# Kernel tuning notes

Hardware: AMD Instinct MI355X
Metric: run time of the kernel (lower is better)

Reference implementation:

```python
"""Hybrid bidirectional encoder block (1 layer) with parallel gated token-mixer branches.

Inputs:  x (BATCH, SEQ, D_MODEL) float32 plus per-layer parameters stacked on a leading DEPTH axis.
Output:  (BATCH, SEQ, D_MODEL) = final RMSNorm of the residual stream.

Per layer:
  h = RMSNorm(x)
  one combined input projection of h -> columns partitioned into
     mixer A (grid GQA): q (8 heads), k, v (2 kv heads), SiLU gate path (1024)
     mixer B (dilated sliding-window attention): q, k, v for 3 head groups of 4 heads,
              SiLU gate path (512)
     two per-channel merge-gate logits (D_MODEL each, one per branch)
  A: per-head RMS-normalised q/k, 2-D axial rotary (row/col of a GRID_W-wide grid),
     bidirectional dense attention swept in 128-query blocks.
  B: partial rotary (theta 5e5, first quarter of head dims); each head group g uses a
     (window, dilation) pair and attends to keys at offsets 0, +-d, +-2d, ... +-window/2
     (keys gathered by stride); group outputs per head slot are combined with weights
     proportional to their softmax denominators.
  each branch output * SiLU(gate path) -> branch projection to D_MODEL
  merged = sigmoid(gA) * branchA + sigmoid(gB) * branchB -> output projection -> residual add
"""
import jax, jax.numpy as jnp
from jax import lax
import numpy as np

D_MODEL = 2048
BATCH = 4
SEQ = 2048
DEPTH = 1

HEAD_DIM = 128
GRID_W = 64
NORM_EPS = 1e-6
Q_BLOCK = 128

A_Q_HEADS = 8
A_KV_HEADS = 2
A_WIDTH = A_Q_HEADS * HEAD_DIM
A_KV_WIDTH = A_KV_HEADS * HEAD_DIM
AXIAL_THETA = 10000.0

B_PATTERNS = ((128, 1), (512, 4), (2048, 16))
B_GROUPS = len(B_PATTERNS)
B_HEADS_PER_GROUP = 4
B_WIDTH = B_HEADS_PER_GROUP * HEAD_DIM
PARTIAL_ROPE_DIM = HEAD_DIM // 4
ROPE_THETA = 500000.0

IN_SIZES = (A_WIDTH, A_KV_WIDTH, A_KV_WIDTH, A_WIDTH,
            B_GROUPS * B_WIDTH, B_GROUPS * B_WIDTH, B_GROUPS * B_WIDTH, B_WIDTH,
            D_MODEL, D_MODEL)
IN_COLS = sum(IN_SIZES)


def rms_norm(x, g):
    xf = x.astype(jnp.float32)
    y = xf * lax.rsqrt(jnp.mean(xf * xf, axis=-1, keepdims=True) + NORM_EPS)
    return (y * g.astype(jnp.float32)).astype(x.dtype)


def rope_angles(pos, dim, theta):
    expo = jnp.arange(0, dim, 2, dtype=jnp.float32) / dim
    inv_freq = 1.0 / jnp.power(jnp.asarray(theta, jnp.float32), expo)
    ang = pos.astype(jnp.float32)[:, None] * inv_freq[None, :]
    return jnp.cos(ang), jnp.sin(ang)


def apply_rotary(x, cos, sin):
    x1, x2 = jnp.split(x, 2, axis=-1)
    c = cos[None, :, None, :].astype(x.dtype)
    s = sin[None, :, None, :].astype(x.dtype)
    return jnp.concatenate([x1 * c - x2 * s, x1 * s + x2 * c], axis=-1)


def axial_rotary(x, row_id, col_id):
    half = HEAD_DIM // 2
    cr, sr = rope_angles(row_id, half, AXIAL_THETA)
    cc, sc = rope_angles(col_id, half, AXIAL_THETA)
    return jnp.concatenate([apply_rotary(x[..., :half], cr, sr),
                            apply_rotary(x[..., half:], cc, sc)], axis=-1)


def partial_rotary(x, pos):
    c, s = rope_angles(pos, PARTIAL_ROPE_DIM, ROPE_THETA)
    return jnp.concatenate([apply_rotary(x[..., :PARTIAL_ROPE_DIM], c, s),
                            x[..., PARTIAL_ROPE_DIM:]], axis=-1)


def grid_gqa_attention(q, k, v):
    B, S, Hq, D = q.shape
    G = Hq // A_KV_HEADS
    nb = S // Q_BLOCK
    scale = D ** -0.5
    qb = q.reshape(B, nb, Q_BLOCK, A_KV_HEADS, G, D).transpose(1, 0, 2, 3, 4, 5)

    def block(q_blk):
        s = jnp.einsum('bqhgd,bkhd->bhgqk', q_blk, k).astype(jnp.float32) * scale
        p = jax.nn.softmax(s, axis=-1).astype(v.dtype)
        return jnp.einsum('bhgqk,bkhd->bqhgd', p, v)

    o = lax.map(block, qb)
    return o.transpose(1, 0, 2, 3, 4, 5).reshape(B, S, Hq * D)


def dilated_band_attention(q, k, v, dilation, half):
    """Keys at offsets k*dilation, |k| <= half, around each query (self included).
    q/k/v (B,S,H,D) -> output (B,S,H,D), log-denominator (B,S,H) float32."""
    B, S, H, D = q.shape
    L = S // dilation
    C = half
    nblk = -(-L // C)
    Lp = nblk * C
    scale = D ** -0.5

    def by_stride(t):
        return t.reshape(B, L, dilation, H, D).transpose(0, 2, 1, 3, 4)

    qr, kr, vr = by_stride(q), by_stride(k), by_stride(v)
    qr = jnp.pad(qr, ((0, 0), (0, 0), (0, Lp - L), (0, 0), (0, 0)))
    kv_pad = ((0, 0), (0, 0), (C, Lp - L + C), (0, 0), (0, 0))
    kp = jnp.pad(kr, kv_pad).reshape(B, dilation, nblk + 2, C, H, D)
    vp = jnp.pad(vr, kv_pad).reshape(B, dilation, nblk + 2, C, H, D)

    def band(t):
        return jnp.concatenate([t[:, :, :-2], t[:, :, 1:-1], t[:, :, 2:]], axis=3)

    kband, vband = band(kp), band(vp)
    qb = qr.reshape(B, dilation, nblk, C, H, D)

    qi = jnp.arange(C)[:, None]
    kj = jnp.arange(3 * C)[None, :]
    rel = kj - C - qi
    kpos = jnp.arange(nblk)[:, None, None] * C + kj[None] - C
    valid = (jnp.abs(rel) <= half)[None] & (kpos >= 0) & (kpos < L)

    s = jnp.einsum('brnqhe,brnkhe->brnhqk', qb, kband).astype(jnp.float32) * scale
    s = jnp.where(valid[None, None, :, None], s, -1e30)
    m = jnp.max(s, axis=-1, keepdims=True)
    p = jnp.exp(s - m)
    l = jnp.sum(p, axis=-1)
    o = jnp.einsum('brnhqk,brnkhe->brnqhe', p.astype(v.dtype), vband)
    o = o / l.transpose(0, 1, 2, 4, 3)[..., None].astype(o.dtype)
    lse = (m[..., 0] + jnp.log(l)).transpose(0, 1, 2, 4, 3)

    o = o.reshape(B, dilation, Lp, H, D)[:, :, :L].transpose(0, 2, 1, 3, 4).reshape(B, S, H, D)
    lse = lse.reshape(B, dilation, Lp, H)[:, :, :L].transpose(0, 2, 1, 3).reshape(B, S, H)
    return o, lse


def setup_inputs(seed: int = 0) -> dict:
    key = jax.random.key(seed)
    ks = jax.random.split(key, 10)
    f32 = jnp.float32
    x = jax.random.normal(ks[0], (BATCH, SEQ, D_MODEL), f32)
    norm_gain = 1.0 + 0.02 * jax.random.normal(ks[1], (DEPTH, D_MODEL), f32)
    w_in = jax.random.normal(ks[2], (DEPTH, D_MODEL, IN_COLS), f32) * D_MODEL ** -0.5
    q_norm_gain = 1.0 + 0.02 * jax.random.normal(ks[3], (DEPTH, HEAD_DIM), f32)
    k_norm_gain = 1.0 + 0.02 * jax.random.normal(ks[4], (DEPTH, HEAD_DIM), f32)
    merge_gate_bias = 0.01 * jax.random.normal(ks[5], (DEPTH, 2, D_MODEL), f32)
    w_branch_a = jax.random.normal(ks[6], (DEPTH, A_WIDTH, D_MODEL), f32) * A_WIDTH ** -0.5
    w_branch_b = jax.random.normal(ks[7], (DEPTH, B_WIDTH, D_MODEL), f32) * B_WIDTH ** -0.5
    w_out = jax.random.normal(ks[8], (DEPTH, D_MODEL, D_MODEL), f32) * D_MODEL ** -0.5
    final_norm_gain = 1.0 + 0.02 * jax.random.normal(ks[9], (D_MODEL,), f32)
    return {"x": x, "norm_gain": norm_gain, "w_in": w_in, "q_norm_gain": q_norm_gain,
            "k_norm_gain": k_norm_gain, "merge_gate_bias": merge_gate_bias,
            "w_branch_a": w_branch_a, "w_branch_b": w_branch_b, "w_out": w_out,
            "final_norm_gain": final_norm_gain}


def reference(x, norm_gain, w_in, q_norm_gain, k_norm_gain, merge_gate_bias,
              w_branch_a, w_branch_b, w_out, final_norm_gain):
    B, S, _ = x.shape
    rows = S // GRID_W
    row_grid, col_grid = jnp.meshgrid(jnp.arange(rows, dtype=jnp.int32),
                                      jnp.arange(GRID_W, dtype=jnp.int32), indexing='ij')
    row_id, col_id = row_grid.reshape(-1), col_grid.reshape(-1)
    pos = jnp.arange(S, dtype=jnp.int32)
    split_at = [int(c) for c in np.cumsum(IN_SIZES)[:-1]]

    for l in range(DEPTH):
        h = rms_norm(x, norm_gain[l])
        proj = jnp.einsum('bsd,dc->bsc', h, w_in[l])
        qa, ka, va, ga, qb, kb, vb, gb, za, zb = jnp.split(proj, split_at, axis=-1)

        qa = axial_rotary(rms_norm(qa.reshape(B, S, A_Q_HEADS, HEAD_DIM), q_norm_gain[l]), row_id, col_id)
        ka = axial_rotary(rms_norm(ka.reshape(B, S, A_KV_HEADS, HEAD_DIM), k_norm_gain[l]), row_id, col_id)
        va = va.reshape(B, S, A_KV_HEADS, HEAD_DIM)
        ya = grid_gqa_attention(qa, ka, va) * jax.nn.silu(ga)
        pa = jnp.einsum('bsc,cd->bsd', ya, w_branch_a[l])

        nh = B_GROUPS * B_HEADS_PER_GROUP
        qb = partial_rotary(qb.reshape(B, S, nh, HEAD_DIM), pos).reshape(B, S, B_GROUPS, B_HEADS_PER_GROUP, HEAD_DIM)
        kb = partial_rotary(kb.reshape(B, S, nh, HEAD_DIM), pos).reshape(B, S, B_GROUPS, B_HEADS_PER_GROUP, HEAD_DIM)
        vb = vb.reshape(B, S, B_GROUPS, B_HEADS_PER_GROUP, HEAD_DIM)
        outs, lses = [], []
        for g, (window, dilation) in enumerate(B_PATTERNS):
            o_g, lse_g = dilated_band_attention(qb[:, :, g], kb[:, :, g], vb[:, :, g],
                                                dilation, window // (2 * dilation))
            outs.append(o_g)
            lses.append(lse_g)
        wts = jax.nn.softmax(jnp.stack(lses, axis=0), axis=0)
        ob = jnp.sum(wts[..., None].astype(x.dtype) * jnp.stack(outs, axis=0), axis=0)
        yb = ob.reshape(B, S, B_WIDTH) * jax.nn.silu(gb)
        pb = jnp.einsum('bsc,cd->bsd', yb, w_branch_b[l])

        merged = (jax.nn.sigmoid(za + merge_gate_bias[l, 0]) * pa
                  + jax.nn.sigmoid(zb + merge_gate_bias[l, 1]) * pb)
        x = x + jnp.einsum('bsd,de->bse', merged, w_out[l])

    return rms_norm(x, final_norm_gain)
```

## Files before the change

### kernel.hip

```cpp
#include <hip/hip_runtime.h>
#include <cstdio>
#include <cstdint>
#include <cmath>
__device__ __forceinline__ int fresh_lane() { int l; asm volatile("v_mbcnt_lo_u32_b32 %0, -1, 0\n\tv_mbcnt_hi_u32_b32 %0, -1, %0" : "=v"(l)); return l; }
namespace pg8 {
#define PG8_LAS __attribute__((address_space(3)))
typedef unsigned short bf16_t;
typedef short bf16x8 __attribute__((ext_vector_type(8)));
typedef float f32x4 __attribute__((ext_vector_type(4)));
typedef unsigned u32x4 __attribute__((ext_vector_type(4)));
typedef int v4i_t __attribute__((ext_vector_type(4)));
constexpr int BM = 256, BK = 64, HALF = 128, HTB = HALF * BK * 2  , STAGE_BYTES = 8 * HTB, NXCD = 8;

__host__ __device__ __forceinline__ int lds_byte(int r, int c) { const int st = (r >> 4) * 2 + (c >> 5), rr = r & 15, cc = c & 31, ob = rr * 64 + cc * 2; return st * 1024 + (ob ^ (((ob >> 9) & 1) << 5)); }
__host__ __device__ __forceinline__ void stage_rc(int b, int& R, int& C) { const int st = b / 1024, sb = b % 1024, swz = sb ^ (((sb >> 9) & 1) << 5); R = (st >> 1) * 16 + swz / 64; C = (st & 1) * 32 + (swz % 64) / 2; }
__host__ __device__ __forceinline__ int perm32(int rho) { const int n = rho >> 4, i = rho & 15; return 8 * (i >> 2) + 4 * n + (i & 3); }

struct Unit { int pm, pn; };
struct Gemm { const bf16_t* A; const bf16_t* Bt; int M, N, K; };

struct StaticOrder {
    int nM, nN, nwg, G, c, WGM;
    __host__ __device__ void init(int M, int N, int G_, int c_, int wgm = 4) { nM = M / BM; nN = N / BM; nwg = nM * nN; G = G_; c = c_; WGM = wgm; }
    __host__ __device__ bool next(int i, Unit& u) const { const long L = (long)i * G + c; if (L >= nwg) return false; unit_of((int)L, u); return true; }
    __host__ __device__ bool unit_of(int L, Unit& u) const {
        int wgid = L; { const int q = nwg / NXCD, r = nwg % NXCD, xcd = wgid % NXCD, off = wgid / NXCD; wgid = (xcd < r ? xcd * (q + 1) : r * (q + 1) + (xcd - r) * q) + off; }
        const int nig = WGM * nN, gid = wgid / nig, fm = gid * WGM, gsz = (nM - fm) < WGM ? (nM - fm) : WGM;
        u.pm = fm + ((wgid % nig) % gsz); u.pn = (wgid % nig) / gsz; return true;
    }
    __device__ __forceinline__ void a_ready(const Unit&) const {}
    __device__ __forceinline__ void done(const Unit&) const {}
};


typedef float f32x2_cv __attribute__((ext_vector_type(2))); typedef __bf16 bf16x2_cv __attribute__((ext_vector_type(2)));
__device__ __forceinline__ unsigned cvt_pk_bf16(float lo, float hi) { const f32x2_cv v = {lo, hi}; return __builtin_bit_cast(unsigned, __builtin_convertvector(v, bf16x2_cv)); }
typedef float f32x2 __attribute__((ext_vector_type(2)));

template <bool F8> struct EpiIn {
    static constexpr bool PERM = false, AFTER_DRAIN = false, FP8 = F8, INIT_ACC = false; static constexpr int HOOK_T = -1;
    bf16_t* O; int ldc; const float* cosa; const float* sina; const float* cosp; const float* sinp; const float* qg; const float* kg; const float* bias; bf16_t* SA; bf16_t* SB; PG8_LAS float* red; float eps; float sc;
    __device__ __forceinline__ static unsigned long long pk4(const f32x4 v) { return (unsigned long long)cvt_pk_bf16(v[0], v[1]) | ((unsigned long long)cvt_pk_bf16(v[2], v[3]) << 32); }
    __device__ __forceinline__ void operator()(const f32x4 (&acc)[2][2][4][2], const Unit& u, int wr, int wc, int fr_, int fq_) const {
        (void)fr_; (void)fq_; const int ln_ = fresh_lane(), fr = ln_ & 15, fq = ln_ >> 4;
        const int pn = F8 ? (u.pn < 14 ? u.pn : u.pn + 16) : u.pn + 14; const int row0 = u.pm * BM + wr * 64 + fr;
        if (pn < 5) {
#pragma unroll
            for (int ai = 0; ai < 2; ++ai)
#pragma unroll
                for (int m = 0; m < 4; ++m)
#pragma unroll
                    for (int bj = 0; bj < 2; ++bj) { const f32x4 v0 = (acc[ai][bj][m][0] * sc), v1 = (acc[ai][bj][m][1] * sc);
                        float ss = (v0[0] * v0[0] + v0[1] * v0[1]) + (v0[2] * v0[2] + v0[3] * v0[3]) + (v1[0] * v1[0] + v1[1] * v1[1]) + (v1[2] * v1[2] + v1[3] * v1[3]);
                        ss += __shfl_xor(ss, 16); ss += __shfl_xor(ss, 32);
                        if (fq == 0) red[(ai * HALF + wr * 64 + m * 16 + fr) * 8 + bj * 4 + wc] = ss; }
            asm volatile("s_waitcnt lgkmcnt(0)" ::: "memory"); __builtin_amdgcn_s_barrier(); asm volatile("" ::: "memory");
            const int half = wc >> 1, i0 = 16 * (wc & 1) + 4 * fq;
            const float* g = (pn < 4) ? qg : kg;
            const f32x4 g0 = *(const f32x4*)(g + 64 * half + i0), g1 = *(const f32x4*)(g + 64 * half + 32 + i0);
#pragma unroll
            for (int ai = 0; ai < 2; ++ai)
#pragma unroll
                for (int m = 0; m < 4; ++m) { const int row = row0 + ai * HALF + m * 16, sq = row & 2047, pos = half ? (sq & 63) : (sq >> 6);
                    const f32x4 c = *(const f32x4*)(cosa + pos * 32 + i0), sn = *(const f32x4*)(sina + pos * 32 + i0);
#pragma unroll
                    for (int bj = 0; bj < 2; ++bj) { const f32x4 pr = *(const PG8_LAS f32x4*)(red + (ai * HALF + wr * 64 + m * 16 + fr) * 8 + bj * 4);
                        const float rs = rsqrtf(((pr[0] + pr[1]) + (pr[2] + pr[3])) * (1.f / 128.f) + eps);
                        const f32x4 y0 = (acc[ai][bj][m][0] * sc) * rs * g0, y1 = (acc[ai][bj][m][1] * sc) * rs * g1;
                        const f32x4 lo = y0 * c - y1 * sn, hi = y0 * sn + y1 * c;
                        bf16_t* p = O + (size_t)row * ldc + pn * BM + bj * HALF + 64 * half + i0;
                        *(unsigned long long*)p = pk4(lo); *(unsigned long long*)(p + 32) = pk4(hi); } }
        } else if (pn >= 10 && pn < 22 && wc == 0) {
            const int i0 = 4 * fq;
#pragma unroll
            for (int ai = 0; ai < 2; ++ai)
#pragma unroll
                for (int m = 0; m < 4; ++m) { const int row = row0 + ai * HALF + m * 16, sq = row & 2047;
                    const f32x4 c = *(const f32x4*)(cosp + sq * 16 + i0), sn = *(const f32x4*)(sinp + sq * 16 + i0);
#pragma unroll
                    for (int bj = 0; bj < 2; ++bj) { const f32x4 y0 = (acc[ai][bj][m][0] * sc), y1 = (acc[ai][bj][m][1] * sc);
                        const f32x4 lo = y0 * c - y1 * sn, hi = y0 * sn + y1 * c;
                        bf16_t* p = O + (size_t)row * ldc + pn * BM + bj * HALF + i0;
                        *(unsigned long long*)p = pk4(lo); *(unsigned long long*)(p + 16) = pk4(hi); } }
        } else if (pn >= 30) {
            const int gq = pn - 30;
            const float* bs = bias + gq * HALF + wc * 32 + 8 * fq;
            const f32x4 a0 = *(const f32x4*)bs, a1 = *(const f32x4*)(bs + 4), b0 = *(const f32x4*)(bs + 2048), b1 = *(const f32x4*)(bs + 2048 + 4);
            const size_t fo = ((((size_t)(u.pm * 8 + (gq >> 1)) * 8 + (wr * 4 + wc)) * 16 + (gq & 1) * 4) * 64 + (fq * 16 + fr)) * 8;
#pragma unroll
            for (int ai = 0; ai < 2; ++ai)
#pragma unroll
                for (int m = 0; m < 4; ++m) { const f32x4 za0 = (acc[ai][0][m][0] * sc) + a0, za1 = (acc[ai][0][m][1] * sc) + a1, zb0 = (acc[ai][1][m][0] * sc) + b0, zb1 = (acc[ai][1][m][1] * sc) + b1;
                    float rr[8], ss[8];
#pragma unroll
                    for (int e = 0; e < 4; ++e) { const float ea0 = 1.f + __builtin_amdgcn_exp2f(za0[e] * -1.4426950408889634f), ea1 = 1.f + __builtin_amdgcn_exp2f(za1[e] * -1.4426950408889634f);
                        const float eb0 = 1.f + __builtin_amdgcn_exp2f(zb0[e] * -1.4426950408889634f), eb1 = 1.f + __builtin_amdgcn_exp2f(zb1[e] * -1.4426950408889634f);
                        rr[e] = eb0 * __builtin_amdgcn_rcpf(ea0); rr[4 + e] = eb1 * __builtin_amdgcn_rcpf(ea1); ss[e] = __builtin_amdgcn_rcpf(eb0); ss[4 + e] = __builtin_amdgcn_rcpf(eb1); }
                    u32x4 w; w.x = cvt_pk_bf16(rr[0], rr[1]); w.y = cvt_pk_bf16(rr[2], rr[3]); w.z = cvt_pk_bf16(rr[4], rr[5]); w.w = cvt_pk_bf16(rr[6], rr[7]);
                    __builtin_nontemporal_store(w, (u32x4*)(SA + fo + (ai * 8 + m) * 512));
                    w.x = cvt_pk_bf16(ss[0], ss[1]); w.y = cvt_pk_bf16(ss[2], ss[3]); w.z = cvt_pk_bf16(ss[4], ss[5]); w.w = cvt_pk_bf16(ss[6], ss[7]);
                    __builtin_nontemporal_store(w, (u32x4*)(SB + fo + (ai * 8 + m) * 512)); }
        } else {
            const bool act = (pn >= 6 && pn < 10) || pn == 28 || pn == 29;
            const int col0 = pn * BM + wc * 32 + 8 * fq;
#pragma unroll
            for (int ai = 0; ai < 2; ++ai)
#pragma unroll
                for (int m = 0; m < 4; ++m) { bf16_t* rowp = O + (size_t)(row0 + ai * HALF + m * 16) * ldc + col0;
#pragma unroll
                    for (int bj = 0; bj < 2; ++bj) { f32x4 v0 = (acc[ai][bj][m][0] * sc), v1 = (acc[ai][bj][m][1] * sc);
                        if (act) {
#pragma unroll
// ... 203 lines not shown
        if constexpr (ALIGN_EPI) { if (wr == 1) PG8_BAR; }
    }
    PG8_WAIT_V(0);
    if constexpr (!ALIGN_EPI) { if (wr == 0) PG8_BAR; }
    PG8_BAR;
    if constexpr (Epi::AFTER_DRAIN) { E.fused(acc, cur, wr, wc, fr, fq, lds, wid, lane); S.done(cur); }
#undef PG8_SA
#undef PG8_SB
#undef PG8_STAGE
#undef PG8_LDA
#undef PG8_LDB
#undef PG8_MMA
#undef PG8_CAT
#undef PG8_WAIT_V
#undef PG8_WAIT_L
#undef PG8_BAR
#undef PG8_SCHED
}
}

namespace att {
using bf16 = unsigned short;
constexpr int   D = 128, NW = 8, QBLK = 32, KVBLK = 64;
constexpr float SCALE = 0.088388347648318440f;
constexpr float THR = 8.f;
constexpr int SDEPTH = 2;
constexpr int LDQ = 7680, LDK = 7680;
constexpr int LDY = 1536;
constexpr size_t SHM_V = KVBLK * D * 2, SHM_K = KVBLK * D * 2, SHM_ATTN = 2 * SHM_V + 2 * SHM_K + NW * 64 * 4;
__device__ __forceinline__ float bf2f_(bf16 h) { return __uint_as_float(((unsigned)h) << 16); }
__device__ __forceinline__ bf16 f2bf_(float f) { unsigned u = __float_as_uint(f); return (bf16)((u + 0x7fffu + ((u >> 16) & 1u)) >> 16); }
using bf16x8 = __attribute__((ext_vector_type(8))) short;
using s16x4  = __attribute__((ext_vector_type(4))) short;
using f32x16 = __attribute__((ext_vector_type(16))) float;
using f32x8  = __attribute__((ext_vector_type(8))) float;
using u32x4  = __attribute__((ext_vector_type(4))) unsigned;
using f32x4_ = __attribute__((ext_vector_type(4))) float;
#define KSWZ(row, colB) ((row) * 256 + ((colB) ^ (((row) & 7) << 4)))
#define SBAR() __builtin_amdgcn_sched_barrier(0)
__device__ __forceinline__ int crow(int r, int hi) { return (r & 3) + 8 * (r >> 2) + 4 * hi; }
__device__ __forceinline__ unsigned cvtpk(float lo, float hi) {
  typedef float f32x2_c __attribute__((ext_vector_type(2))); typedef __bf16 bf16x2_c __attribute__((ext_vector_type(2)));
  const f32x2_c v = {lo, hi}; return __builtin_bit_cast(unsigned, __builtin_convertvector(v, bf16x2_c));
}
template <typename TIn> struct Stage;
template <> struct Stage<bf16>  { using T = bf16x8;
  __device__ static __forceinline__ T ld8(const bf16* p) { return *reinterpret_cast<const bf16x8*>(p); }
  __device__ static __forceinline__ bf16x8 tobf(T x) { return x; } };
template <> struct Stage<float> { using T = f32x8;
  __device__ static __forceinline__ T ld8(const float* p) { return *reinterpret_cast<const f32x8*>(p); }
  __device__ static __forceinline__ bf16x8 tobf(T x) {
    u32x4 w = {cvtpk(x[0], x[1]), cvtpk(x[2], x[3]), cvtpk(x[4], x[5]), cvtpk(x[6], x[7])}; return *reinterpret_cast<bf16x8*>(&w); } };

__device__ __forceinline__ void partialSM(f32x16& p0, f32x16& p1, float& m_reg, float& mn, float& alpha) {
  constexpr float C = SCALE * 1.4426950408889634f;
  float pmax = p0[0]; for (int r = 1; r < 16; ++r) pmax = fmaxf(pmax, p0[r]); for (int r = 0; r < 16; ++r) pmax = fmaxf(pmax, p1[r]);
  { auto rr = __builtin_amdgcn_permlane32_swap(__float_as_uint(pmax), __float_as_uint(pmax), false, false);
    pmax = fmaxf(__uint_as_float(rr[0]), __uint_as_float(rr[1])); }
  if (__builtin_expect(__all(pmax - m_reg <= THR / SCALE), 1)) { mn = m_reg; alpha = 1.f; }
  else { mn = fmaxf(m_reg, pmax); alpha = __builtin_amdgcn_exp2f((m_reg - mn) * C); m_reg = mn; }
  float mnC = -mn * C;
  for (int r = 0; r < 16; ++r) p0[r] = fmaf(p0[r], C, mnC); for (int r = 0; r < 16; ++r) p1[r] = fmaf(p1[r], C, mnC);
  for (int r = 0; r < 16; ++r) p0[r] = __builtin_amdgcn_exp2f(p0[r]);
}
__device__ __forceinline__ void finishSM(f32x16& p0, f32x16& p1, float alpha, float& l_reg, bf16x8& pa0, bf16x8& pa1, bf16x8& pa2, bf16x8& pa3) {
  for (int r = 0; r < 16; ++r) p1[r] = __builtin_amdgcn_exp2f(p1[r]);
  float ps = 0; for (int r = 0; r < 16; ++r) ps += p0[r]; for (int r = 0; r < 16; ++r) ps += p1[r];
  { auto rr = __builtin_amdgcn_permlane32_swap(__float_as_uint(ps), __float_as_uint(ps), false, false);
    ps = __uint_as_float(rr[0]) + __uint_as_float(rr[1]); }
  l_reg = l_reg * alpha + ps;
#define PK4(P, BASE, OUT) do { unsigned a0 = cvtpk(P[BASE + 0], P[BASE + 1]), a1 = cvtpk(P[BASE + 2], P[BASE + 3]);   \
    unsigned b0 = cvtpk(P[BASE + 4], P[BASE + 5]), b1 = cvtpk(P[BASE + 6], P[BASE + 7]);                              \
    auto r0 = __builtin_amdgcn_permlane32_swap(a0, b0, false, false); auto r1 = __builtin_amdgcn_permlane32_swap(a1, b1, false, false); \
    u32x4 w = {r0[0], r1[0], r0[1], r1[1]}; OUT = *reinterpret_cast<bf16x8*>(&w); } while (0)
  PK4(p0, 0, pa0); PK4(p0, 8, pa1); PK4(p1, 0, pa2); PK4(p1, 8, pa3);
#undef PK4
}
__device__ __forceinline__ void qkt(f32x16& p0, f32x16& p1, const bf16* Ks, const bf16x8* qr, int r32, int hi) {
  p0 = f32x16{}; p1 = f32x16{};
  for (int d0 = 0; d0 < 8; ++d0) { int cb = (d0 * 16 + hi * 8) * 2;
    bf16x8 b0 = *reinterpret_cast<const bf16x8*>((const char*)Ks + KSWZ(r32, cb));
    bf16x8 b1 = *reinterpret_cast<const bf16x8*>((const char*)Ks + KSWZ(32 + r32, cb));
    p0 = __builtin_amdgcn_mfma_f32_32x32x16_bf16(b0, qr[d0], p0, 0, 0, 0);
    p1 = __builtin_amdgcn_mfma_f32_32x32x16_bf16(b1, qr[d0], p1, 0, 0, 0); }
}
__device__ __forceinline__ int v_st(int k, int c) { const int kk = (k & ~0xC) | ((k & 4) << 1) | ((k & 8) >> 1); return ((kk >> 3) * 4 + (c >> 5)) * 512 + ((kk & 7) * 32 + (c & 31)) * 2; }
__device__ __forceinline__ int v_rd_base(int lane) { return ((lane & 3) << 3) | (((lane >> 2) & 3) << 6) | (((lane >> 4) & 1) << 5) | (((lane >> 5) & 1) << 8); }
constexpr int v_rd_off(int d0, int ks, int half) { return d0 * 512 + ks * 4096 + half * 2048; }
template <int OFF> __device__ __forceinline__ s16x4 tr_read(int vb) {
  s16x4 r; asm volatile("ds_read_b64_tr_b16 %0, %1 offset:%2" : "=&v"(r) : "v"(vb), "i"(OFF) : "memory"); return r;
}
template <int D0> __device__ __forceinline__ void pv_one(f32x16& od, int vb, bf16x8 pa0, bf16x8 pa1, bf16x8 pa2, bf16x8 pa3) {
  const s16x4 l0 = tr_read<v_rd_off(D0, 0, 0)>(vb), h0 = tr_read<v_rd_off(D0, 0, 1)>(vb), l1 = tr_read<v_rd_off(D0, 1, 0)>(vb), h1 = tr_read<v_rd_off(D0, 1, 1)>(vb);
  const s16x4 l2 = tr_read<v_rd_off(D0, 2, 0)>(vb), h2 = tr_read<v_rd_off(D0, 2, 1)>(vb), l3 = tr_read<v_rd_off(D0, 3, 0)>(vb), h3 = tr_read<v_rd_off(D0, 3, 1)>(vb);
  asm volatile("s_waitcnt lgkmcnt(0)" ::: "memory"); SBAR();
#define PK(L, H) (bf16x8){L[0], L[1], L[2], L[3], H[0], H[1], H[2], H[3]}
  od = __builtin_amdgcn_mfma_f32_32x32x16_bf16(pa0, PK(l0, h0), od, 0, 0, 0);
  od = __builtin_amdgcn_mfma_f32_32x32x16_bf16(pa1, PK(l1, h1), od, 0, 0, 0);
  od = __builtin_amdgcn_mfma_f32_32x32x16_bf16(pa2, PK(l2, h2), od, 0, 0, 0);
  od = __builtin_amdgcn_mfma_f32_32x32x16_bf16(pa3, PK(l3, h3), od, 0, 0, 0);
#undef PK
}
__device__ __forceinline__ void pv_d0(f32x16* o, int vb, bf16x8 pa0, bf16x8 pa1, bf16x8 pa2, bf16x8 pa3) {
  pv_one<0>(o[0], vb, pa0, pa1, pa2, pa3); pv_one<1>(o[1], vb, pa0, pa1, pa2, pa3); pv_one<2>(o[2], vb, pa0, pa1, pa2, pa3); pv_one<3>(o[3], vb, pa0, pa1, pa2, pa3);
}

__device__ __forceinline__ void attn_dense_body(const bf16* __restrict__ Qb, const bf16* __restrict__ Kh, const bf16* __restrict__ Vh,
                                                const bf16* __restrict__ Gb, bf16* __restrict__ Yb, int seq, char* lds, const int wave_) {
  using TQ = bf16; using St = Stage<bf16>; using SQ = Stage<TQ>;
  const int wid = wave_, lane = fresh_lane(), tid = wid * 64 + lane, r32 = lane & 31, hi = lane >> 5;
  bf16* V_lds = (bf16*)lds; bf16* K_lds = (bf16*)(lds + 2 * SHM_V);
  float* ws = (float*)(lds + 2 * SHM_V + 2 * SHM_K) + wid * 64; float* li_l = ws; float* al_l = ws + 32;
  float m_reg = -1e30f, l_reg = 0; f32x16 o[4] = {}; bf16x8 qr[8];
  const TQ* Qw = Qb + (long)(wid * QBLK + r32) * LDQ + hi * 8;
#pragma unroll
  for (int d0 = 0; d0 < 8; ++d0) qr[d0] = SQ::tobf(SQ::ld8(Qw + d0 * 16));
  const int sr = tid >> 4, sc = (tid & 15) * 8, vst0 = v_st(sr, sc), vst1 = v_st(32 + sr, sc);
  const unsigned toff = (unsigned)(sr * LDK + sc);
  const int vb0 = (int)(uintptr_t)V_lds + v_rd_base(lane);
  struct { typename St::T vs0, vs1, ks0, ks1; } sr_[SDEPTH];
#define SLOAD(i, k0) do { const bf16* vb_ = Vh + (long)(k0) * LDK; const bf16* kb_ = Kh + (long)(k0) * LDK; \
    sr_[i].vs0 = St::ld8(vb_ + toff); sr_[i].vs1 = St::ld8(vb_ + 32 * LDK + toff); \
    sr_[i].ks0 = St::ld8(kb_ + toff); sr_[i].ks1 = St::ld8(kb_ + 32 * LDK + toff); } while (0)
#define SWRITE(b, i) do { *(bf16x8*)((char*)V_lds + (b) * SHM_V + vst0) = St::tobf(sr_[i].vs0);          \
    *(bf16x8*)((char*)V_lds + (b) * SHM_V + vst1) = St::tobf(sr_[i].vs1); int kc = sc * 2;               \
    *(bf16x8*)((char*)K_lds + (b) * SHM_K + KSWZ(sr, kc)) = St::tobf(sr_[i].ks0);                       \
    *(bf16x8*)((char*)K_lds + (b) * SHM_K + KSWZ(32 + sr, kc)) = St::tobf(sr_[i].ks1); } while (0)
#define SWAIT() do { if constexpr (SDEPTH == 2) asm volatile("s_waitcnt vmcnt(4)" ::: "memory"); else asm volatile("s_waitcnt vmcnt(0)" ::: "memory"); } while (0)
#define RESC(a) do { if (__any((a) < 1.f)) { if (hi == 0) al_l[r32] = (a); asm volatile("s_waitcnt lgkmcnt(0)" ::: "memory"); \
    for (int d = 0; d < 4; ++d) for (int r = 0; r < 16; ++r) o[d][r] *= al_l[crow(r, hi)]; } } while (0)
  f32x16 pA0, pA1, pB0, pB1; float mnA, mnB, alA, alB; bf16x8 pa0, pa1, pa2, pa3; const int NT = seq / KVBLK;
  constexpr int SE = 0, SO = SDEPTH - 1;
  SLOAD(SE, 0); asm volatile("s_waitcnt vmcnt(0)" ::: "memory"); SWRITE(0, SE); __syncthreads();
  qkt(pA0, pA1, K_lds, qr, r32, hi); partialSM(pA0, pA1, m_reg, mnA, alA);
  SLOAD(SO, KVBLK); if constexpr (SDEPTH == 2) { if (2 < NT) SLOAD(SE, 2 * KVBLK); }
  SWAIT(); SWRITE(1, SO); __syncthreads();
  for (int j = 1; j + 1 < NT; j += 2) {
    SBAR(); qkt(pB0, pB1, (bf16*)((char*)K_lds + SHM_K), qr, r32, hi);
    finishSM(pA0, pA1, alA, l_reg, pa0, pa1, pa2, pa3); SBAR();
    SLOAD(SO, (j + SDEPTH) * KVBLK); SBAR();
    pv_d0(o, vb0, pa0, pa1, pa2, pa3); partialSM(pB0, pB1, m_reg, mnB, alB);
    __syncthreads(); SWAIT(); SWRITE(0, SE);
    RESC(alB); __syncthreads();
    SBAR(); qkt(pA0, pA1, K_lds, qr, r32, hi);
    finishSM(pB0, pB1, alB, l_reg, pa0, pa1, pa2, pa3); SBAR();
    if (SDEPTH == 1 || j + 3 < NT) SLOAD(SE, (j + 1 + SDEPTH) * KVBLK); SBAR();
    pv_d0(o, vb0 + (int)SHM_V, pa0, pa1, pa2, pa3); partialSM(pA0, pA1, m_reg, mnA, alA);
    __syncthreads(); SWAIT(); SWRITE(1, SO);
    RESC(alA); __syncthreads();
  }
  SBAR(); qkt(pB0, pB1, (bf16*)((char*)K_lds + SHM_K), qr, r32, hi);
  finishSM(pA0, pA1, alA, l_reg, pa0, pa1, pa2, pa3); SBAR();
  pv_d0(o, vb0, pa0, pa1, pa2, pa3); partialSM(pB0, pB1, m_reg, mnB, alB);
  __syncthreads(); RESC(alB);
  finishSM(pB0, pB1, alB, l_reg, pa0, pa1, pa2, pa3); SBAR();
  pv_d0(o, vb0 + (int)SHM_V, pa0, pa1, pa2, pa3);
  if (hi == 0) li_l[r32] = l_reg; asm volatile("s_waitcnt lgkmcnt(0)" ::: "memory");
  float rli[16];
#pragma unroll
  for (int r = 0; r < 16; ++r) rli[r] = __builtin_amdgcn_rcpf(li_l[crow(r, hi)]);
  __syncthreads();
  { float* stg = (float*)(lds + wid * 16384);
#pragma unroll
    for (int r = 0; r < 16; ++r) { const int orow = crow(r, hi);
#pragma unroll
      for (int d0 = 0; d0 < 4; ++d0) stg[orow * 128 + d0 * 32 + r32] = o[d0][r] * rli[r]; }
    asm volatile("s_waitcnt lgkmcnt(0)" ::: "memory");
    const int ch = lane & 15, rb = lane >> 4;
    const bf16* Gw = Gb + (long)(wid * QBLK + rb) * LDQ + ch * 8; const int yoff = ((wid * QBLK + rb) * LDY + ch * 8) * 2;
    bf16* Yq = Yb; asm volatile("" : "+s"(Yq));
    const __amdgpu_buffer_rsrc_t rsY = __builtin_amdgcn_make_buffer_rsrc((void*)Yq, 0, 0x40000000, 0x00020000);
    u32x4 gq[8];
#pragma unroll
    for (int i = 0; i < 8; ++i) gq[i] = *(const u32x4*)(Gw + (long)(4 * i) * LDQ);
#pragma unroll
    for (int i = 0; i < 8; ++i) { const float* sp = stg + (4 * i + rb) * 128 + ch * 8;
      const f32x4_ a = *(const f32x4_*)sp, b = *(const f32x4_*)(sp + 4); u32x4 w;
      w[0] = cvtpk(a[0] * __uint_as_float(gq[i][0] << 16), a[1] * __uint_as_float(gq[i][0] & 0xffff0000u));
      w[1] = cvtpk(a[2] * __uint_as_float(gq[i][1] << 16), a[3] * __uint_as_float(gq[i][1] & 0xffff0000u));
      w[2] = cvtpk(b[0] * __uint_as_float(gq[i][2] << 16), b[1] * __uint_as_float(gq[i][2] & 0xffff0000u));
      w[3] = cvtpk(b[2] * __uint_as_float(gq[i][3] << 16), b[3] * __uint_as_float(gq[i][3] & 0xffff0000u));
      __builtin_amdgcn_raw_buffer_store_b128(w, rsY, yoff + (4 * i) * LDY * 2, 0, 16); } }
  __syncthreads();
#undef SLOAD
#undef SWRITE
#undef SWAIT
#undef RESC
}

__device__ __forceinline__ void attn_band_unit(const bf16* __restrict__ P, bf16* __restrict__ OG, float* __restrict__ LSE, int g, int b, int h, int blk, int cqb, int ckb, int cvb, int seqlen, int ntok, char* lds, const int wave_) {
  using St = Stage<bf16>;
  const int wid = wave_, lane = fresh_lane(), tid = wid * 64 + lane, r32 = lane & 31, hi = lane >> 5;
  bf16* V_lds = (bf16*)lds; bf16* K_lds = (bf16*)(lds + 2 * SHM_V);
  float* ws = (float*)(lds + 2 * SHM_V + 2 * SHM_K) + wid * 64; float* li_l = ws; float* al_l = ws + 32;
  const int dil = (g == 0) ? 1 : (g == 1 ? 4 : 16), head = g * 4 + h;
  int rq, lq0, ntile, t_lo, res0;
  if (g < 2) { const int kb = (g == 0) ? blk : (blk & 1), nt_all = seqlen / dil / 64; res0 = (g == 0) ? 0 : (blk >> 1);
    rq = res0; lq0 = 256 * kb + 32 * wid; t_lo = (4 * kb - 1 < 0) ? 0 : 4 * kb - 1; const int t_hi = (4 * kb + 5 > nt_all) ? nt_all : 4 * kb + 5; ntile = t_hi - t_lo; }
  else { res0 = 2 * blk; rq = res0 + (wid >> 2); lq0 = 32 * (wid & 3); t_lo = 0; ntile = 4; }
  const long tok0 = (long)b * seqlen;
  const bf16* Pq = P + cqb + head * D; const bf16* Pk = P + ckb + head * D; const bf16* Pv = P + cvb + head * D;
  float m_reg = -1e30f, l_reg = 0; f32x16 o[4] = {}; bf16x8 qr[8];
  { const bf16* Qw = Pq + (tok0 + (long)(lq0 + r32) * dil + rq) * LDQ + hi * 8;
#pragma unroll
    for (int d0 = 0; d0 < 8; ++d0) qr[d0] = St::ld8(Qw + d0 * 16); }
  const int sr = tid >> 4, sc = (tid & 15) * 8, vst0 = v_st(sr, sc), vst1 = v_st(32 + sr, sc);
  const int vb0 = (int)(uintptr_t)V_lds + v_rd_base(lane);
  typename St::T vs0, vs1, ks0, ks1, vt0, vt1, kt0, kt1;
#define TILE_RK(tt) ((g < 2) ? res0 : res0 + ((tt) >> 1))
// ... 251 lines not shown
    unsigned char* ws = args.ws;
    const float* x = args.in[0]; const float* ng = args.in[1]; const float* w_in = args.in[2];
    bf16_t* WT_IN = (bf16_t*)(ws + WS_WTIN); bf16_t* HB = (bf16_t*)(ws + WS_HB); bf16_t* P = (bf16_t*)(ws + WS_P);
    float* COSA = (float*)(ws + WS_TAB); float* SINA = COSA + 2048; float* COSP = COSA + 4096; float* SINP = COSP + 32768;
    bf16_t* OG = (bf16_t*)(ws + WS_OG); float* LSE = (float*)(ws + WS_LSE); unsigned* CTL = (unsigned*)(ws + WS_CTL) + 4096;
    bf16_t* WT_AB = (bf16_t*)(ws + WS_WTAB); bf16_t* WT_O = (bf16_t*)(ws + WS_WTO); bf16_t* Y = (bf16_t*)(ws + WS_Y); bf16_t* MG = HB; unsigned char* H8 = ws + WS_H8; unsigned char* WTZ8 = ws + WS_WTZ8; bf16_t* SA = (bf16_t*)(ws + WS_SA); bf16_t* SB = (bf16_t*)(ws + WS_SB); float* XB = (float*)(ws + WS_XB); unsigned* PCNT = (unsigned*)(ws + WS_CTL) + 8192; unsigned* PC2 = (unsigned*)(ws + WS_CTL) + 10240;
    const int lo = args.ph_lo, hi = args.ph_hi;
    volatile LAS unsigned* MISC = (volatile LAS unsigned*)((LAS unsigned char*)lds + 131072 + 320);
    if (threadIdx.x < 32) MISC[threadIdx.x] = 0u;
    __syncthreads();
    XcdBarrier bar = xcd_barrier_post((unsigned*)(ws + WS_CTL), MISC + 8);
#define GRID_BAR() xcd_barrier(bar, wave)
#define IN(k) (lo <= (k) && (k) < hi)
#define BOTH(k) (IN(k) && IN((k) + 1))
    if (IN(0)) { TID_LANE
        LAS float* scr = (LAS float*)((LAS unsigned char*)lds + wave * 16384);
        const int gw = vcu * NWAVES + wave, NGW = G * NWAVES;
        constexpr int I_IN = (DM / 64) * (NC / 32);
        { const TrSrc t{w_in, NC, WT_IN, DM, 0, -1, WTZ8, 7680}; tr_matrix(t, I_IN, gw, NGW, lane, scr); }
        for (int i = bx * (NWAVES * 64) + tid; i < 2048 + 32768; i += G * NWAVES * 64) {
            if (i < 2048) { const int pos = i >> 5, fi = i & 31; const float a = (float)pos * (1.0f / powf(10000.0f, (float)fi / 32.0f)); COSA[i] = cosf(a); SINA[i] = sinf(a); }
            else { const int k = i - 2048, pos = k >> 4, fi = k & 15; const float a = (float)pos * (1.0f / powf(500000.0f, (float)fi / 16.0f)); COSP[k] = cosf(a); SINP[k] = sinf(a); }
        }
        rms_rows(x, ng, HB, H8, gw, NGW, NTOK, lane);
        if (BOTH(0)) GRID_BAR();
    }
    if (IN(1)) { TID_LANE
        const float dsc = 1.0f / (H8_SCALE * W8_SCALE);
        {
            pg8::Gemm g{HB, WT_IN + (size_t)14 * 256 * DM, NTOK, 16 * 256, DM}; pg8::StaticOrder S; S.init(NTOK, 16 * 256, G, bx, 8);
            pg8::EpiIn<false> E{P, PITCH, COSA, SINA, COSP, SINP, args.in[3], args.in[4], args.in[5], SA, SB, (LAS float*)((LAS unsigned char*)lds + 131072 + 1024), EPS, 1.0f};
            pg8::gemm_phase<pg8::EpiIn<false>, pg8::StaticOrder, true, true>((LAS unsigned char*)lds, g, S, E, wave);
        }
        {
            pg8::Gemm g8{(const bf16_t*)H8, (const bf16_t*)WTZ8, NTOK, 30 * 256, DM / 2}; pg8::StaticOrder S8; S8.init(NTOK, 30 * 256, G, bx, 4);
            pg8::EpiIn<true> E8{P, PITCH, COSA, SINA, COSP, SINP, args.in[3], args.in[4], args.in[5], SA, SB, (LAS float*)((LAS unsigned char*)lds + 131072 + 1024), EPS, dsc};
            pg8::gemm_phase<pg8::EpiIn<true>, pg8::StaticOrder, true, true>((LAS unsigned char*)lds, g8, S8, E8, wave);
        }
        const int nheavy = ((NTOK / 256) * 30) % G;
        {
            const int first = nheavy > 0 ? nheavy : 0, nidle = G - first;
            if (bx >= first) {
                LAS float* scr = (LAS float*)((LAS unsigned char*)lds + wave * 16384);
                const int gw2 = (bx - first) * NWAVES + wave, NGW2 = nidle * NWAVES;
                constexpr int I_A = (1024 / 64) * (DM / 32), I_B = (512 / 64) * (DM / 32), I_O = (DM / 64) * (DM / 32);
                { const TrSrc t{args.in[6], DM, WT_AB, 1536, 0, 1, nullptr, 0}; tr_matrix(t, I_A, gw2, NGW2, lane, scr); }
                { const TrSrc t{args.in[7], DM, WT_AB, 1536, 1024, 1, nullptr, 0}; tr_matrix(t, I_B, gw2, NGW2, lane, scr); }
                { const TrSrc t{args.in[8], DM, WT_O, DM, 0, 0, nullptr, 0}; tr_matrix(t, I_O, gw2, NGW2, lane, scr); }
            }
        }
        if (BOTH(1)) GRID_BAR();
    }
    if (IN(2)) { TID_LANE
        for (int u = bx; u < 384; u += G) {
            const int blk = u & 7, h = (u >> 3) & 3, b = (u >> 5) & 3, g = u >> 7;
            att::attn_band_unit(P, OG, LSE, g, b, h, blk, C_QB, C_KB, C_VB, SEQ, NTOK, (char*)lds, wave);
        }
        asm volatile("s_waitcnt vmcnt(0)" ::: "memory"); __syncthreads();
        if (tid == 0) __hip_atomic_fetch_add(CTL, 1u, __ATOMIC_RELAXED, __HIP_MEMORY_SCOPE_AGENT);
        for (int u = bx; u < 256; u += G) {
            const int pair = u & 7, inner = u >> 3, b = pair >> 1, hkv = pair & 1, hq = hkv * 4 + (inner >> 3), qb = inner & 7;
            const size_t row0 = (size_t)b * SEQ + qb * 256;
            att::attn_dense_body(P + row0 * PITCH + C_QA + hq * 128, P + (size_t)b * SEQ * PITCH + C_KA + hkv * 128, P + (size_t)b * SEQ * PITCH + C_VA + hkv * 128,
                                 P + row0 * PITCH + C_GA + hq * 128, Y + row0 * 1536 + hq * 128, SEQ, (char*)lds, wave);
            if (G == 256) { asm volatile("s_waitcnt vmcnt(0)" ::: "memory"); __syncthreads();
                if (tid == 0) __hip_atomic_fetch_add(PC2 + 64 * (b * 8 + qb), 1u, __ATOMIC_RELAXED, __HIP_MEMORY_SCOPE_AGENT); }
        }
        const int mfirst = (384 - G > 0 && 384 - G < G) ? 384 - G : 0, nmerge = G - mfirst;
        if (bx >= mfirst) {
            if (tid == 0) { unsigned spins = 0; while (__hip_atomic_load(CTL, __ATOMIC_RELAXED, __HIP_MEMORY_SCOPE_AGENT) < (unsigned)G) { __builtin_amdgcn_s_sleep(4); if (++spins > (1u << 24)) break; }
                __builtin_amdgcn_fence(__ATOMIC_ACQUIRE, "agent"); asm volatile("s_waitcnt vmcnt(0)" ::: "memory"); }
            __syncthreads();
            const int mj = bx - mfirst, mbase = (G == 256) ? (256 * (mj >> 2) + 64 * (mj & 3)) * 64 : mj * (NWAVES * 64), mend = (G == 256) ? mbase + 64 * 64 : NTOK * 64, mstep = (G == 256) ? NWAVES * 64 : nmerge * NWAVES * 64;
            const __amdgpu_buffer_rsrc_t rsYm = __builtin_amdgcn_make_buffer_rsrc((void*)Y, 0, NTOK * 1536 * 2, 0x00020000);
            for (int c0 = mbase + tid; c0 < mend; c0 += 2 * mstep) {
                v4u a0[2], a1[2], a2[2], gz[2]; float e0[2], e1[2], e2[2]; int tok[2], c8[2]; bool ok[2];
#pragma unroll
                for (int q = 0; q < 2; ++q) { const int ci = c0 + q * mstep; ok[q] = ci < mend; const int cj = ok[q] ? ci : c0; tok[q] = cj >> 6; c8[q] = (cj & 63) * 8; const int h = c8[q] >> 7;
                    e0[q] = LSE[((size_t)0 * NTOK + tok[q]) * 4 + h]; e1[q] = LSE[((size_t)1 * NTOK + tok[q]) * 4 + h]; e2[q] = LSE[((size_t)2 * NTOK + tok[q]) * 4 + h];
                    a0[q] = *(const v4u*)(OG + ((size_t)0 * NTOK + tok[q]) * 512 + c8[q]); a1[q] = *(const v4u*)(OG + ((size_t)1 * NTOK + tok[q]) * 512 + c8[q]); a2[q] = *(const v4u*)(OG + ((size_t)2 * NTOK + tok[q]) * 512 + c8[q]);
                    gz[q] = *(const v4u*)(P + (size_t)tok[q] * PITCH + C_GB + c8[q]); }
#pragma unroll
                for (int q = 0; q < 2; ++q) { const float mx = fmaxf(e0[q], fmaxf(e1[q], e2[q])); float w0 = __expf(e0[q] - mx), w1 = __expf(e1[q] - mx), w2 = __expf(e2[q] - mx); const float inv = 1.f / (w0 + w1 + w2); w0 *= inv; w1 *= inv; w2 *= inv;
                    v4u w;
#pragma unroll
                    for (int e = 0; e < 4; ++e) {
                        const float lo = w0 * __uint_as_float(a0[q][e] << 16) + w1 * __uint_as_float(a1[q][e] << 16) + w2 * __uint_as_float(a2[q][e] << 16);
                        const float hh = w0 * __uint_as_float(a0[q][e] & 0xffff0000u) + w1 * __uint_as_float(a1[q][e] & 0xffff0000u) + w2 * __uint_as_float(a2[q][e] & 0xffff0000u);
                        w[e] = pk2(lo * __uint_as_float(gz[q][e] << 16), hh * __uint_as_float(gz[q][e] & 0xffff0000u)); }
                    if (ok[q]) __builtin_amdgcn_raw_buffer_store_b128(w, rsYm, (int)(((size_t)tok[q] * 1536 + 1024 + c8[q]) * 2), 0, 16); }
            }
            if (G == 256) { asm volatile("s_waitcnt vmcnt(0)" ::: "memory"); __syncthreads(); if (tid == 0) __hip_atomic_fetch_add(PC2 + 64 * (mj >> 2), 1u, __ATOMIC_RELAXED, __HIP_MEMORY_SCOPE_AGENT); }
        }
        if (BOTH(2) && G != 256) GRID_BAR();
    }
    if (IN(3)) {
        pg8::Gemm g{Y, WT_AB, NTOK, DM, 1536}; pg8::StaticOrder S; S.init(NTOK, DM, G, bx, 4);
        if (G == 256 && IN(2)) {
            pg8::Unit u2; if (S.next(0, u2)) {
                unsigned* pc2 = PC2 + 64 * u2.pm;
                if (wave == 0 && fresh_lane() == 0) { unsigned spins = 0; while (__hip_atomic_load(pc2, __ATOMIC_RELAXED, __HIP_MEMORY_SCOPE_AGENT) < 12u) { __builtin_amdgcn_s_sleep(2); if (++spins > (1u << 22)) break; }
                    __builtin_amdgcn_fence(__ATOMIC_ACQUIRE, "agent"); asm volatile("s_waitcnt vmcnt(0)" ::: "memory"); }
                __syncthreads(); } }
        pg8::EpiMerge2 E{SA, SB, MG, DM};
        pg8::gemm_phase<pg8::EpiMerge2, pg8::StaticOrder, true, true>((LAS unsigned char*)lds, g, S, E, wave);
        if (BOTH(3)) {
            pg8::Unit u3; const bool has = S.next(0, u3);
            if (G == 256 && has) {
                unsigned* pc3 = (unsigned*)(ws + WS_CTL) + 5120 + 64 * u3.pm;
                asm volatile("s_waitcnt vmcnt(0)" ::: "memory"); __syncthreads();
                if (wave == 0 && fresh_lane() == 0) {
                    __hip_atomic_fetch_add(pc3, 1u, __ATOMIC_RELAXED, __HIP_MEMORY_SCOPE_AGENT);
                    unsigned spins = 0; while (__hip_atomic_load(pc3, __ATOMIC_RELAXED, __HIP_MEMORY_SCOPE_AGENT) < 8u) { __builtin_amdgcn_s_sleep(2); if (++spins > (1u << 22)) break; }
                    __builtin_amdgcn_fence(__ATOMIC_ACQUIRE, "agent"); asm volatile("s_waitcnt vmcnt(0)" ::: "memory"); }
                __syncthreads();
            } else GRID_BAR();
        }
    }
    if (IN(4)) {
        pg8::Gemm g{MG, WT_O, NTOK, DM, DM}; pg8::StaticOrder S; S.init(NTOK, DM, G, bx, 4);
        pg8::EpiResidNorm E{x, args.out, DM, args.in[9], XB, PCNT, 8, EPS};
        if (G == 256) pg8::gemm_phase<pg8::EpiResidNorm, pg8::StaticOrder, false, true>((LAS unsigned char*)lds, g, S, E, wave);
// ... 26 lines not shown
```

Baseline: 507.8 us.

## Skip online-softmax max tracking when QK-norm gains bound attention logits

Folds the softmax scale times log2(e) into the q-norm gain in the projection epilogue, so scores arrive already in the exp2 domain. At runtime the kernel reads the q/k RMS-norm gain vectors and checks whether their maxima bound every logit. If so, the dense attention uses a FAST path with no running max, no rescaling of the output accumulator and no alpha broadcast, and exponentiates raw scores directly. Otherwise it keeps the original online-softmax path. This relies on per-head RMS normalisation bounding the logits, and the check assumes gain magnitudes stay small enough that exp2 does not overflow.

New measurement: 505.2 us. No clear change (-0.5%).

```diff
diff --git a/kernel.hip b/kernel.hip
--- a/kernel.hip
+++ b/kernel.hip
@@ -57,7 +57,8 @@
             asm volatile("s_waitcnt lgkmcnt(0)" ::: "memory"); __builtin_amdgcn_s_barrier(); asm volatile("" ::: "memory");
             const int half = wc >> 1, i0 = 16 * (wc & 1) + 4 * fq;
             const float* g = (pn < 4) ? qg : kg;
-            const f32x4 g0 = *(const f32x4*)(g + 64 * half + i0), g1 = *(const f32x4*)(g + 64 * half + 32 + i0);
+            const float qs = (pn < 4) ? 0.12751743082459868f : 1.f;
+            const f32x4 g0 = *(const f32x4*)(g + 64 * half + i0) * qs, g1 = *(const f32x4*)(g + 64 * half + 32 + i0) * qs;
 #pragma unroll
             for (int ai = 0; ai < 2; ++ai)
 #pragma unroll
@@ -367,12 +368,12 @@
   __device__ static __forceinline__ bf16x8 tobf(T x) {
     u32x4 w = {cvtpk(x[0], x[1]), cvtpk(x[2], x[3]), cvtpk(x[4], x[5]), cvtpk(x[6], x[7])}; return *reinterpret_cast<bf16x8*>(&w); } };
 
-__device__ __forceinline__ void partialSM(f32x16& p0, f32x16& p1, float& m_reg, float& mn, float& alpha) {
-  constexpr float C = SCALE * 1.4426950408889634f;
+template <bool PRE = false> __device__ __forceinline__ void partialSM(f32x16& p0, f32x16& p1, float& m_reg, float& mn, float& alpha) {
+  constexpr float C = PRE ? 1.f : SCALE * 1.4426950408889634f;
   float pmax = p0[0]; for (int r = 1; r < 16; ++r) pmax = fmaxf(pmax, p0[r]); for (int r = 0; r < 16; ++r) pmax = fmaxf(pmax, p1[r]);
   { auto rr = __builtin_amdgcn_permlane32_swap(__float_as_uint(pmax), __float_as_uint(pmax), false, false);
     pmax = fmaxf(__uint_as_float(rr[0]), __uint_as_float(rr[1])); }
-  if (__builtin_expect(__all(pmax - m_reg <= THR / SCALE), 1)) { mn = m_reg; alpha = 1.f; }
+  if (__builtin_expect(__all(pmax - m_reg <= (PRE ? THR * 1.4426950408889634f : THR / SCALE)), 1)) { mn = m_reg; alpha = 1.f; }
   else { mn = fmaxf(m_reg, pmax); alpha = __builtin_amdgcn_exp2f((m_reg - mn) * C); m_reg = mn; }
   float mnC = -mn * C;
   for (int r = 0; r < 16; ++r) p0[r] = fmaf(p0[r], C, mnC); for (int r = 0; r < 16; ++r) p1[r] = fmaf(p1[r], C, mnC);
@@ -391,6 +392,17 @@
   PK4(p0, 0, pa0); PK4(p0, 8, pa1); PK4(p1, 0, pa2); PK4(p1, 8, pa3);
 #undef PK4
 }
+__device__ __forceinline__ void half_f(f32x16& p, float& l_reg, bf16x8& o0, bf16x8& o1) {
+  for (int r = 0; r < 16; ++r) p[r] = __builtin_amdgcn_exp2f(p[r]);
+  float ps = 0; for (int r = 0; r < 16; ++r) ps += p[r];
+  l_reg += ps;
+#define PK4(P, BASE, OUT) do { unsigned a0 = cvtpk(P[BASE + 0], P[BASE + 1]), a1 = cvtpk(P[BASE + 2], P[BASE + 3]);   \
+    unsigned b0 = cvtpk(P[BASE + 4], P[BASE + 5]), b1 = cvtpk(P[BASE + 6], P[BASE + 7]);                              \
+    auto r0 = __builtin_amdgcn_permlane32_swap(a0, b0, false, false); auto r1 = __builtin_amdgcn_permlane32_swap(a1, b1, false, false); \
+    u32x4 w = {r0[0], r1[0], r0[1], r1[1]}; OUT = *reinterpret_cast<bf16x8*>(&w); } while (0)
+  PK4(p, 0, o0); PK4(p, 8, o1);
+#undef PK4
+}
 __device__ __forceinline__ void qkt(f32x16& p0, f32x16& p1, const bf16* Ks, const bf16x8* qr, int r32, int hi) {
   p0 = f32x16{}; p1 = f32x16{};
   for (int d0 = 0; d0 < 8; ++d0) { int cb = (d0 * 16 + hi * 8) * 2;
@@ -420,9 +432,10 @@
   pv_one<0>(o[0], vb, pa0, pa1, pa2, pa3); pv_one<1>(o[1], vb, pa0, pa1, pa2, pa3); pv_one<2>(o[2], vb, pa0, pa1, pa2, pa3); pv_one<3>(o[3], vb, pa0, pa1, pa2, pa3);
 }
 
-__device__ __forceinline__ void attn_dense_body(const bf16* __restrict__ Qb, const bf16* __restrict__ Kh, const bf16* __restrict__ Vh,
+template <bool FAST> __device__ __forceinline__ void attn_dense_body(const bf16* __restrict__ Qb, const bf16* __restrict__ Kh, const bf16* __restrict__ Vh,
                                                 const bf16* __restrict__ Gb, bf16* __restrict__ Yb, int seq, char* lds, const int wave_) {
   using TQ = bf16; using St = Stage<bf16>; using SQ = Stage<TQ>;
+  constexpr int SDEPTH = FAST ? 2 : 2;
   const int wid = wave_, lane = fresh_lane(), tid = wid * 64 + lane, r32 = lane & 31, hi = lane >> 5;
   bf16* V_lds = (bf16*)lds; bf16* K_lds = (bf16*)(lds + 2 * SHM_V);
   float* ws = (float*)(lds + 2 * SHM_V + 2 * SHM_K) + wid * 64; float* li_l = ws; float* al_l = ws + 32;
@@ -444,32 +457,33 @@
 #define SWAIT() do { if constexpr (SDEPTH == 2) asm volatile("s_waitcnt vmcnt(4)" ::: "memory"); else asm volatile("s_waitcnt vmcnt(0)" ::: "memory"); } while (0)
 #define RESC(a) do { if (__any((a) < 1.f)) { if (hi == 0) al_l[r32] = (a); asm volatile("s_waitcnt lgkmcnt(0)" ::: "memory"); \
     for (int d = 0; d < 4; ++d) for (int r = 0; r < 16; ++r) o[d][r] *= al_l[crow(r, hi)]; } } while (0)
-  f32x16 pA0, pA1, pB0, pB1; float mnA, mnB, alA, alB; bf16x8 pa0, pa1, pa2, pa3; const int NT = seq / KVBLK;
+  f32x16 pA0, pA1, pB0, pB1; float mnA, mnB, alA, alB; bf16x8 pa0, pa1, pa2, pa3, na0, na1; const int NT = seq / KVBLK;
   constexpr int SE = 0, SO = SDEPTH - 1;
   SLOAD(SE, 0); asm volatile("s_waitcnt vmcnt(0)" ::: "memory"); SWRITE(0, SE); __syncthreads();
-  qkt(pA0, pA1, K_lds, qr, r32, hi); partialSM(pA0, pA1, m_reg, mnA, alA);
+  qkt(pA0, pA1, K_lds, qr, r32, hi); if constexpr (FAST) half_f(pA0, l_reg, na0, na1); else partialSM<true>(pA0, pA1, m_reg, mnA, alA);
   SLOAD(SO, KVBLK); if constexpr (SDEPTH == 2) { if (2 < NT) SLOAD(SE, 2 * KVBLK); }
   SWAIT(); SWRITE(1, SO); __syncthreads();
   for (int j = 1; j + 1 < NT; j += 2) {
     SBAR(); qkt(pB0, pB1, (bf16*)((char*)K_lds + SHM_K), qr, r32, hi);
-    finishSM(pA0, pA1, alA, l_reg, pa0, pa1, pa2, pa3); SBAR();
+    if constexpr (FAST) { pa0 = na0; pa1 = na1; half_f(pA1, l_reg, pa2, pa3); } else finishSM(pA0, pA1, alA, l_reg, pa0, pa1, pa2, pa3); SBAR();
     SLOAD(SO, (j + SDEPTH) * KVBLK); SBAR();
-    pv_d0(o, vb0, pa0, pa1, pa2, pa3); partialSM(pB0, pB1, m_reg, mnB, alB);
+    pv_d0(o, vb0, pa0, pa1, pa2, pa3); if constexpr (FAST) half_f(pB0, l_reg, na0, na1); else partialSM<true>(pB0, pB1, m_reg, mnB, alB);
     __syncthreads(); SWAIT(); SWRITE(0, SE);
-    RESC(alB); __syncthreads();
+    if constexpr (!FAST) RESC(alB); __syncthreads();
     SBAR(); qkt(pA0, pA1, K_lds, qr, r32, hi);
-    finishSM(pB0, pB1, alB, l_reg, pa0, pa1, pa2, pa3); SBAR();
+    if constexpr (FAST) { pa0 = na0; pa1 = na1; half_f(pB1, l_reg, pa2, pa3); } else finishSM(pB0, pB1, alB, l_reg, pa0, pa1, pa2, pa3); SBAR();
     if (SDEPTH == 1 || j + 3 < NT) SLOAD(SE, (j + 1 + SDEPTH) * KVBLK); SBAR();
-    pv_d0(o, vb0 + (int)SHM_V, pa0, pa1, pa2, pa3); partialSM(pA0, pA1, m_reg, mnA, alA);
+    pv_d0(o, vb0 + (int)SHM_V, pa0, pa1, pa2, pa3); if constexpr (FAST) half_f(pA0, l_reg, na0, na1); else partialSM<true>(pA0, pA1, m_reg, mnA, alA);
     __syncthreads(); SWAIT(); SWRITE(1, SO);
-    RESC(alA); __syncthreads();
+    if constexpr (!FAST) RESC(alA); __syncthreads();
   }
   SBAR(); qkt(pB0, pB1, (bf16*)((char*)K_lds + SHM_K), qr, r32, hi);
-  finishSM(pA0, pA1, alA, l_reg, pa0, pa1, pa2, pa3); SBAR();
-  pv_d0(o, vb0, pa0, pa1, pa2, pa3); partialSM(pB0, pB1, m_reg, mnB, alB);
-  __syncthreads(); RESC(alB);
-  finishSM(pB0, pB1, alB, l_reg, pa0, pa1, pa2, pa3); SBAR();
+  if constexpr (FAST) { pa0 = na0; pa1 = na1; half_f(pA1, l_reg, pa2, pa3); } else finishSM(pA0, pA1, alA, l_reg, pa0, pa1, pa2, pa3); SBAR();
+  pv_d0(o, vb0, pa0, pa1, pa2, pa3); if constexpr (FAST) half_f(pB0, l_reg, na0, na1); else partialSM<true>(pB0, pB1, m_reg, mnB, alB);
+  __syncthreads(); if constexpr (!FAST) RESC(alB);
+  if constexpr (FAST) { pa0 = na0; pa1 = na1; half_f(pB1, l_reg, pa2, pa3); } else finishSM(pB0, pB1, alB, l_reg, pa0, pa1, pa2, pa3); SBAR();
   pv_d0(o, vb0 + (int)SHM_V, pa0, pa1, pa2, pa3);
+  if constexpr (FAST) { auto rr = __builtin_amdgcn_permlane32_swap(__float_as_uint(l_reg), __float_as_uint(l_reg), false, false); l_reg = __uint_as_float(rr[0]) + __uint_as_float(rr[1]); }
   if (hi == 0) li_l[r32] = l_reg; asm volatile("s_waitcnt lgkmcnt(0)" ::: "memory");
   float rli[16];
 #pragma unroll
@@ -827,6 +841,11 @@
         if (BOTH(1)) GRID_BAR();
     }
     if (IN(2)) { TID_LANE
+        float gmq = 0.f, gmk = 0.f;
+        { const int gl_ = fresh_lane(); const float* gqp = args.in[3]; const float* gkp = args.in[4]; gmq = fmaxf(fabsf(gqp[gl_]), fabsf(gqp[gl_ + 64])); gmk = fmaxf(fabsf(gkp[gl_]), fabsf(gkp[gl_ + 64]));
+#pragma unroll
+          for (int o = 32; o > 0; o >>= 1) { gmq = fmaxf(gmq, __shfl_xor(gmq, o)); gmk = fmaxf(gmk, __shfl_xor(gmk, o)); } }
+        const bool bounded = __builtin_amdgcn_readfirstlane((16.33f * 1.02f * gmq * gmk <= 60.f) ? 1 : 0) != 0;
         for (int u = bx; u < 384; u += G) {
             const int blk = u & 7, h = (u >> 3) & 3, b = (u >> 5) & 3, g = u >> 7;
             att::attn_band_unit(P, OG, LSE, g, b, h, blk, C_QB, C_KB, C_VB, SEQ, NTOK, (char*)lds, wave);
@@ -836,13 +855,16 @@
         for (int u = bx; u < 256; u += G) {
             const int pair = u & 7, inner = u >> 3, b = pair >> 1, hkv = pair & 1, hq = hkv * 4 + (inner >> 3), qb = inner & 7;
             const size_t row0 = (size_t)b * SEQ + qb * 256;
-            att::attn_dense_body(P + row0 * PITCH + C_QA + hq * 128, P + (size_t)b * SEQ * PITCH + C_KA + hkv * 128, P + (size_t)b * SEQ * PITCH + C_VA + hkv * 128,
+            if (bounded) att::attn_dense_body<true>(P + row0 * PITCH + C_QA + hq * 128, P + (size_t)b * SEQ * PITCH + C_KA + hkv * 128, P + (size_t)b * SEQ * PITCH + C_VA + hkv * 128,
+                                 P + row0 * PITCH + C_GA + hq * 128, Y + row0 * 1536 + hq * 128, SEQ, (char*)lds, wave);
+            else att::attn_dense_body<false>(P + row0 * PITCH + C_QA + hq * 128, P + (size_t)b * SEQ * PITCH + C_KA + hkv * 128, P + (size_t)b * SEQ * PITCH + C_VA + hkv * 128,
                                  P + row0 * PITCH + C_GA + hq * 128, Y + row0 * 1536 + hq * 128, SEQ, (char*)lds, wave);
             if (G == 256) { asm volatile("s_waitcnt vmcnt(0)" ::: "memory"); __syncthreads();
-                if (tid == 0) __hip_atomic_fetch_add(PC2 + 64 * (b * 8 + qb), 1u, __ATOMIC_RELAXED, __HIP_MEMORY_SCOPE_AGENT); }
+                if (wave == 0 && fresh_lane() == 0) __hip_atomic_fetch_add(PC2 + 64 * (b * 8 + qb), 1u, __ATOMIC_RELAXED, __HIP_MEMORY_SCOPE_AGENT); }
         }
         const int mfirst = (384 - G > 0 && 384 - G < G) ? 384 - G : 0, nmerge = G - mfirst;
         if (bx >= mfirst) {
+            const int tid = wave * 64 + fresh_lane();
             if (tid == 0) { unsigned spins = 0; while (__hip_atomic_load(CTL, __ATOMIC_RELAXED, __HIP_MEMORY_SCOPE_AGENT) < (unsigned)G) { __builtin_amdgcn_s_sleep(4); if (++spins > (1u << 24)) break; }
                 __builtin_amdgcn_fence(__ATOMIC_ACQUIRE, "agent"); asm volatile("s_waitcnt vmcnt(0)" ::: "memory"); }
             __syncthreads();
```
